# Performance work log

Hardware: AMD Instinct MI355X
Metric: run time of the kernel (lower is better)

The kernel has to match this reference:

```python
"""Hybrid decoder trunk: 4 interleaved layers (MLA, RWKV-7, MLA, RWKV-7), each a single SiLU-gated mixer sub-layer with a 4-head memory cross-attention head group.

Inputs:  x (BATCH, SEQ, D_MODEL) float32, mem (BATCH, 256, D_MODEL) float32,
         positions (BATCH, SEQ) int32 plus per-layer parameters.
Output:  (BATCH, SEQ, D_MODEL) float32, after the final RMSNorm.
"""
import jax
import jax.numpy as jnp
from jax import lax

D_MODEL = 1024
BATCH = 4
SEQ = 8192
DEPTH = 4

N_MEM = 256
X_HEADS = 4
X_HEAD_DIM = 128
X_WIDTH = X_HEADS * X_HEAD_DIM
MLA_HEADS = 12
QK_NOPE = 128
QK_ROPE = 64
V_HEAD = 128
Q_LORA = 384
KV_LORA = 256
ROPE_THETA = 10000.0
MIX_WIDTH = MLA_HEADS * V_HEAD
INNER = MIX_WIDTH + X_WIDTH
RWKV_HEAD = 64
RWKV_HEADS = MIX_WIDTH // RWKV_HEAD
DECAY_LORA = 64
ICLR_LORA = 64
GN_EPS = 64e-5
NORM_EPS = 1e-6
Q_BLOCK = 128
N_MIXERS = 2
N_MLA = (DEPTH + 1) // 2
N_RWKV = DEPTH // 2
MLA_IN = Q_LORA + KV_LORA + QK_ROPE + X_WIDTH + INNER
RWKV_SHIFT = 3 * MIX_WIDTH + DECAY_LORA + ICLR_LORA
RWKV_IN = RWKV_SHIFT + X_WIDTH + INNER


def split_cols(u, sizes):
    out, start = [], 0
    for n in sizes:
        out.append(u[..., start:start + n])
        start += n
    return out


def rmsnorm(x, g):
    xf = x.astype(jnp.float32)
    y = xf * lax.rsqrt(jnp.mean(xf * xf, axis=-1, keepdims=True) + NORM_EPS)
    return (y * g.astype(jnp.float32)).astype(x.dtype)


def rope_tables(positions):
    inv_freq = ROPE_THETA ** (-jnp.arange(0, QK_ROPE, 2, dtype=jnp.float32) / QK_ROPE)
    ang = positions.astype(jnp.float32)[..., None] * inv_freq
    return jnp.cos(ang), jnp.sin(ang)


def apply_rope(x, cos, sin):
    cos = cos.astype(x.dtype)
    sin = sin.astype(x.dtype)
    x1, x2 = x[..., 0::2], x[..., 1::2]
    return jnp.stack([x1 * cos - x2 * sin, x1 * sin + x2 * cos], axis=-1).reshape(x.shape)


def causal_block_attention(q_nope, q_rope, k_nope, k_rope, v):
    B, S, H, _ = q_nope.shape
    n_blocks = S // Q_BLOCK
    scale = (QK_NOPE + QK_ROPE) ** -0.5
    key_idx = jnp.arange(S)

    def to_blocks(t):
        return jnp.moveaxis(t.reshape(B, n_blocks, Q_BLOCK, *t.shape[2:]), 1, 0)

    def one_block(args):
        qn, qr, blk = args
        s = (jnp.einsum('bqhd,bkhd->bhqk', qn, k_nope)
             + jnp.einsum('bqhr,bkr->bhqk', qr, k_rope)).astype(jnp.float32) * scale
        q_idx = blk * Q_BLOCK + jnp.arange(Q_BLOCK)
        s = jnp.where(key_idx[None, :] <= q_idx[:, None], s, -jnp.inf)
        p = jax.nn.softmax(s, axis=-1).astype(v.dtype)
        return jnp.einsum('bhqk,bkhd->bqhd', p, v)

    out = lax.map(one_block, (to_blocks(q_nope), to_blocks(q_rope), jnp.arange(n_blocks)))
    return jnp.moveaxis(out, 0, 1).reshape(B, S, H * V_HEAD)


def mla_mixer(c_q, c_kv, k_rope_raw, cos, sin, q_norm_g, kv_norm_g, w_uq, w_ukv):
    B, S, _ = c_q.shape
    q = (rmsnorm(c_q, q_norm_g) @ w_uq).reshape(B, S, MLA_HEADS, QK_NOPE + QK_ROPE)
    q_nope = q[..., :QK_NOPE]
    q_rope = apply_rope(q[..., QK_NOPE:], cos[:, :, None, :], sin[:, :, None, :])
    kv = (rmsnorm(c_kv, kv_norm_g) @ w_ukv).reshape(B, S, MLA_HEADS, QK_NOPE + V_HEAD)
    k_nope, v = kv[..., :QK_NOPE], kv[..., QK_NOPE:]
    k_rope = apply_rope(k_rope_raw, cos, sin)
    return causal_block_attention(q_nope, q_rope, k_nope, k_rope, v)


def rwkv7_scan(r, w, k, v, kk, a):
    B, S, H, N = r.shape

    def step(state, inp):
        r_t, w_t, k_t, v_t, kk_t, a_t = inp
        sa = jnp.einsum('bhvk,bhk->bhv', state, -kk_t)
        state = (state * w_t[:, :, None, :]
                 + sa[..., None] * (kk_t * a_t)[:, :, None, :]
                 + v_t[..., None] * k_t[:, :, None, :])
        return state, jnp.einsum('bhvk,bhk->bhv', state, r_t)

    xs = tuple(jnp.moveaxis(t, 1, 0) for t in (r, w, k, v, kk, a))
    _, y = lax.scan(step, jnp.zeros((B, H, N, N), jnp.float32), xs)
    return jnp.moveaxis(y, 0, 1)


def rwkv7_mixer(u_shift, mu, w0, w2, a0, a2, k_k, k_a, r_k, gn_w, gn_b):
    B, S, _ = u_shift.shape
    f32 = jnp.float32
    u = u_shift.astype(f32)
    u_prev = jnp.pad(u[:, :-1], ((0, 0), (1, 0), (0, 0)))
    u = u + (u_prev - u) * mu.astype(f32)
    r, k, v, wd, ad = split_cols(u, (MIX_WIDTH, MIX_WIDTH, MIX_WIDTH, DECAY_LORA, ICLR_LORA))
    w = -jax.nn.softplus(-(w0.astype(f32) + jnp.tanh(wd) @ w2.astype(f32))) - 0.5
    decay = jnp.exp(-jnp.exp(w))
    a = jax.nn.sigmoid(a0.astype(f32) + ad @ a2.astype(f32))

    def heads(t):
        return t.reshape(B, S, RWKV_HEADS, RWKV_HEAD)

    kk = heads(k * k_k.astype(f32))
    kk = kk / jnp.maximum(jnp.linalg.norm(kk, axis=-1, keepdims=True), 1e-12)
    k = k * (1.0 + (a - 1.0) * k_a.astype(f32))
    r, decay, k, v, a = heads(r), heads(decay), heads(k), heads(v), heads(a)
    y = rwkv7_scan(r, decay, k, v, kk, a)
    mean = jnp.mean(y, axis=-1, keepdims=True)
    var = jnp.mean(jnp.square(y - mean), axis=-1, keepdims=True)
    y = (y - mean) * lax.rsqrt(var + GN_EPS)
    y = y * gn_w.astype(f32).reshape(RWKV_HEADS, RWKV_HEAD) + gn_b.astype(f32).reshape(RWKV_HEADS, RWKV_HEAD)
    bonus = jnp.sum(r * k * r_k.astype(f32).reshape(RWKV_HEADS, RWKV_HEAD), axis=-1, keepdims=True) * v
    return (y + bonus).reshape(B, S, MIX_WIDTH).astype(u_shift.dtype)


def memory_attention(q, mem_k, mem_v):
    B, S = q.shape[:2]
    s = jnp.einsum('bshd,bmhd->bhsm', q, mem_k).astype(jnp.float32) * X_HEAD_DIM ** -0.5
    p = jax.nn.softmax(s, axis=-1).astype(mem_v.dtype)
    return jnp.einsum('bhsm,bmhd->bshd', p, mem_v).reshape(B, S, X_WIDTH)


def setup_inputs(seed: int = 0) -> dict:
    key = jax.random.key(seed)
    ks = iter(jax.random.split(key, 32))

    def nrm(shape, scale):
        return scale * jax.random.normal(next(ks), shape, jnp.float32)

    def gain(shape):
        return 1.0 + nrm(shape, 0.02)

    def unif(shape, lo, hi):
        return jax.random.uniform(next(ks), shape, jnp.float32, lo, hi)

    x = nrm((BATCH, SEQ, D_MODEL), 1.0)
    mem = nrm((BATCH, N_MEM, D_MODEL), 1.0)
    offset = jax.random.randint(next(ks), (BATCH, 1), 0, 4096, dtype=jnp.int32)
    positions = (offset + jnp.arange(SEQ, dtype=jnp.int32)[None, :]).astype(jnp.int32)
    return {
        'x': x,
        'mem': mem,
        'positions': positions,
        'norm_g': gain((DEPTH, D_MODEL)),
        'mem_norm_g': gain((DEPTH, D_MODEL)),
        'w_mem_kv': nrm((DEPTH, D_MODEL, 2 * X_WIDTH), D_MODEL ** -0.5),
        'w_in_mla': nrm((N_MLA, D_MODEL, MLA_IN), D_MODEL ** -0.5),
        'mla_q_norm_g': gain((N_MLA, Q_LORA)),
        'mla_kv_norm_g': gain((N_MLA, KV_LORA)),
        'mla_w_uq': nrm((N_MLA, Q_LORA, MLA_HEADS * (QK_NOPE + QK_ROPE)), Q_LORA ** -0.5),
        'mla_w_ukv': nrm((N_MLA, KV_LORA, MLA_HEADS * (QK_NOPE + V_HEAD)), KV_LORA ** -0.5),
        'w_in_rwkv': nrm((N_RWKV, D_MODEL, RWKV_IN), D_MODEL ** -0.5),
        'rwkv_mu': unif((N_RWKV, RWKV_SHIFT), 0.0, 1.0),
        'rwkv_w0': unif((N_RWKV, MIX_WIDTH), -6.0, -1.0),
        'rwkv_w2': nrm((N_RWKV, DECAY_LORA, MIX_WIDTH), 0.1 * DECAY_LORA ** -0.5),
        'rwkv_a0': nrm((N_RWKV, MIX_WIDTH), 0.1),
        'rwkv_a2': nrm((N_RWKV, ICLR_LORA, MIX_WIDTH), 0.1 * ICLR_LORA ** -0.5),
        'rwkv_k_k': 0.85 + nrm((N_RWKV, MIX_WIDTH), 0.02),
        'rwkv_k_a': gain((N_RWKV, MIX_WIDTH)),
        'rwkv_r_k': nrm((N_RWKV, MIX_WIDTH), 0.1),
        'rwkv_gn_w': gain((N_RWKV, MIX_WIDTH)),
        'rwkv_gn_b': nrm((N_RWKV, MIX_WIDTH), 0.02),
        'w_out': nrm((DEPTH, INNER, D_MODEL), INNER ** -0.5),
        'final_g': gain((D_MODEL,)),
    }


def reference(x, mem, positions, norm_g, mem_norm_g, w_mem_kv, w_in_mla, mla_q_norm_g,
              mla_kv_norm_g, mla_w_uq, mla_w_ukv, w_in_rwkv, rwkv_mu, rwkv_w0, rwkv_w2,
              rwkv_a0, rwkv_a2, rwkv_k_k, rwkv_k_a, rwkv_r_k, rwkv_gn_w, rwkv_gn_b,
              w_out, final_g):
    B, S, _ = x.shape
    M = mem.shape[1]
    cos, sin = rope_tables(positions)
    for i in range(DEPTH):
        h = rmsnorm(x, norm_g[i])
        m = rmsnorm(mem, mem_norm_g[i])
        mem_k, mem_v = split_cols(m @ w_mem_kv[i], (X_WIDTH, X_WIDTH))
        mem_k = mem_k.reshape(B, M, X_HEADS, X_HEAD_DIM)
        mem_v = mem_v.reshape(B, M, X_HEADS, X_HEAD_DIM)
        j = i // N_MIXERS
        if i % N_MIXERS == 0:
            u = h @ w_in_mla[j]
            c_q, c_kv, k_rope_raw, q_mem, gate = split_cols(
                u, (Q_LORA, KV_LORA, QK_ROPE, X_WIDTH, INNER))
            mix = mla_mixer(c_q, c_kv, k_rope_raw, cos, sin, mla_q_norm_g[j],
                            mla_kv_norm_g[j], mla_w_uq[j], mla_w_ukv[j])
        else:
            u = h @ w_in_rwkv[j]
            u_shift, q_mem, gate = split_cols(u, (RWKV_SHIFT, X_WIDTH, INNER))
            mix = rwkv7_mixer(u_shift, rwkv_mu[j], rwkv_w0[j], rwkv_w2[j], rwkv_a0[j],
                              rwkv_a2[j], rwkv_k_k[j], rwkv_k_a[j], rwkv_r_k[j],
                              rwkv_gn_w[j], rwkv_gn_b[j])
        mem_out = memory_attention(q_mem.reshape(B, S, X_HEADS, X_HEAD_DIM), mem_k, mem_v)
        y = jnp.concatenate([mix, mem_out], axis=-1) * jax.nn.silu(gate)
        x = x + y @ w_out[i]
    return rmsnorm(x, final_g)
```

## Files before the change

kernel.hip:

```cpp
#include <hip/hip_runtime.h>
#include <hip/hip_cooperative_groups.h>
#include <cstdio>
#include <cstring>
namespace cg = cooperative_groups;

#define PROBE_MASK 0
#ifndef MULTI_LAUNCH
#define MULTI_LAUNCH 0
#endif

#define DI __device__ __forceinline__
typedef unsigned short u16;
typedef __attribute__((ext_vector_type(8))) short bf16x8;
typedef __attribute__((ext_vector_type(16))) float f32x16;
typedef __attribute__((ext_vector_type(2))) __bf16 bf2_t;
typedef __attribute__((ext_vector_type(2))) float f2_t;
typedef __attribute__((ext_vector_type(4))) unsigned u32x4;
typedef __attribute__((ext_vector_type(2))) unsigned u32x2;
#define MFMA32(a, b, c) __builtin_amdgcn_mfma_f32_32x32x16_bf16((a), (b), (c), 0, 0, 0)

constexpr int SEQ = 8192, TC = 16384;
constexpr int LDU_M = 3264, LDU_R = 7296;
constexpr int M_CQ = 0, M_CKV = 384, M_KR = 640, M_QM = 704, M_GATE = 1216;
constexpr int R_R = 0, R_K = 1536, R_V = 3072, R_WD = 4608, R_AD = 4672, R_QM = 4736, R_GATE = 5248;
constexpr int SHIFTW = 4736;

constexpr size_t OFF_WT_MEMKV = 0;
constexpr size_t OFF_WT_INMLA = OFF_WT_MEMKV + 4ull * 1024 * 1024 * 2;
constexpr size_t OFF_WT_UQ    = OFF_WT_INMLA + 2ull * 3328 * 1024 * 2;
constexpr size_t OFF_WT_UKV   = OFF_WT_UQ + 2ull * 2304 * 384 * 2;
constexpr size_t OFF_WT_INRW  = OFF_WT_UKV + 2ull * 3072 * 256 * 2;
constexpr size_t OFF_WT_OUT   = OFF_WT_INRW + 2ull * 7296 * 1024 * 2;
constexpr size_t OFF_MEMH     = OFF_WT_OUT + 4ull * 1024 * 2048 * 2;
constexpr size_t OFF_MEMK     = OFF_MEMH + 4ull * 1024 * 1024 * 2;
constexpr size_t OFF_MEMVT    = OFF_MEMK + 4ull * 4 * 4 * 256 * 128 * 2;
constexpr size_t OFF_COS      = OFF_MEMVT + 4ull * 4 * 4 * 256 * 128 * 2;
constexpr size_t OFF_SIN      = OFF_COS + 32768ull * 32 * 4;
constexpr size_t OFF_CNT      = OFF_SIN + 32768ull * 32 * 4;
constexpr size_t OFF_STATE    = OFF_CNT + 256;
constexpr size_t OFF_BND      = OFF_STATE + 96ull * 4096 * 4;
constexpr size_t OFF_H        = OFF_BND + 4ull * 4736 * 2 + 128;
constexpr size_t OFF_R        = OFF_H + 16384ull * 1024 * 2;
constexpr size_t OFF_U        = OFF_R;
constexpr size_t OFF_Q        = OFF_R + 16384ull * 3264 * 2;
constexpr size_t OFF_K        = OFF_Q + 2ull * 12 * 8192 * 192 * 2;
constexpr size_t OFF_VT       = OFF_K + 2ull * 12 * 8192 * 192 * 2;
constexpr size_t OFF_YR       = OFF_R + 16384ull * 7296 * 2;
constexpr size_t OFF_BV       = OFF_YR + 16384ull * 1536 * 2;
constexpr size_t OFF_ST       = OFF_BV + 16384ull * 1536 * 2;
constexpr size_t OFF_BS       = OFF_ST + 16384ull * 24 * 4 * 4;
constexpr size_t WS_NEED      = OFF_BS + 16384ull * 24 * 4;

constexpr int SMEM_BYTES = 110592;

struct Params {
  const float *x, *mem; const int* pos;
  const float *norm_g, *mem_norm_g, *w_mem_kv, *w_in_mla, *q_norm_g, *kv_norm_g, *w_uq, *w_ukv, *w_in_rwkv;
  const float *mu, *w0, *w2, *a0, *a2, *k_k, *k_a, *r_k, *gn_w, *gn_b, *w_out, *final_g;
  float* out; char* ws;
};

DI int otid() { int t = threadIdx.x; asm volatile("" : "+v"(t)); return t; }
DI float bf2f(unsigned v) { return __uint_as_float(v << 16); }
DI unsigned pack2(float a, float b) { f2_t v = {a, b}; bf2_t r = __builtin_convertvector(v, bf2_t); return __builtin_bit_cast(unsigned, r); }
DI u16 f2bf(float a) { return (u16)(pack2(a, 0.f) & 0xffffu); }
DI float ex2(float x) { return __builtin_amdgcn_exp2f(x); }
DI float fexp(float x) { return __builtin_amdgcn_exp2f(x * 1.4426950408889634f); }
DI float frcp(float x) { return __builtin_amdgcn_rcpf(x); }
DI float silu(float g) { return g * frcp(1.f + fexp(-g)); }
DI float wave_sum(float v) { for (int o = 32; o > 0; o >>= 1) v += __shfl_xor(v, o); return v; }
DI int crow(int reg, int h) { return (reg & 3) + 8 * (reg >> 2) + 4 * h; }
DI float dppf(float x, const int ctrl_sel) {
  int xi;
  if (ctrl_sel == 0) xi = __builtin_amdgcn_update_dpp(0, __float_as_int(x), 0xB1, 0xf, 0xf, true);
  else if (ctrl_sel == 1) xi = __builtin_amdgcn_update_dpp(0, __float_as_int(x), 0x4E, 0xf, 0xf, true);
  else xi = __builtin_amdgcn_update_dpp(0, __float_as_int(x), 0x141, 0xf, 0xf, true);
  return __int_as_float(xi);
}
DI float red4(float x) { x += dppf(x, 0); x += dppf(x, 1); return x; }
DI float red8(float x) { x += dppf(x, 0); x += dppf(x, 1); x += dppf(x, 2); return x; }
DI int gtok(bool rw, int c, int lr) { return rw ? ((lr >> 12) * 8192 + c * 4096 + (lr & 4095)) : (c * 16384 + lr); }
DI void unpack8(const uint4& v, float* f) {
  f[0] = bf2f(v.x & 0xffffu); f[1] = bf2f(v.x >> 16); f[2] = bf2f(v.y & 0xffffu); f[3] = bf2f(v.y >> 16);
  f[4] = bf2f(v.z & 0xffffu); f[5] = bf2f(v.z >> 16); f[6] = bf2f(v.w & 0xffffu); f[7] = bf2f(v.w >> 16);
}
DI uint4 pack8(const float* f) { uint4 v; v.x = pack2(f[0], f[1]); v.y = pack2(f[2], f[3]); v.z = pack2(f[4], f[5]); v.w = pack2(f[6], f[7]); return v; }

DI void transpose_tile(const float* __restrict__ src, u16* __restrict__ dst, int K, int N, int tk, int tn, int drow, float* tile) {
  const int tid = otid();
  __syncthreads();
#pragma unroll
  for (int i = 0; i < 4; ++i) {
    int kr = (tid >> 4) + 16 * i, nc = (tid & 15) * 4;
    float4 v = *(const float4*)(src + (size_t)(tk * 64 + kr) * N + tn * 64 + nc);
    tile[kr * 65 + nc] = v.x; tile[kr * 65 + nc + 1] = v.y; tile[kr * 65 + nc + 2] = v.z; tile[kr * 65 + nc + 3] = v.w;
  }
  __syncthreads();
#pragma unroll
  for (int i = 0; i < 2; ++i) {
    int n = (tid >> 3) + 32 * i, kc = (tid & 7) * 8;
    float f[8];
#pragma unroll
    for (int e = 0; e < 8; ++e) f[e] = tile[(kc + e) * 65 + n];
    *(uint4*)(dst + (size_t)(drow + n) * K + tk * 64 + kc) = pack8(f);
  }
}

DI void rms_row_bf16(const float* __restrict__ src, const float* __restrict__ g, u16* __restrict__ dst, int lane) {
  float4 v[4]; float ss = 0.f;
#pragma unroll
  for (int i = 0; i < 4; ++i) { v[i] = *(const float4*)(src + i * 256 + lane * 4); ss += v[i].x * v[i].x + v[i].y * v[i].y + v[i].z * v[i].z + v[i].w * v[i].w; }
  ss = wave_sum(ss);
  float rs = rsqrtf(ss * (1.f / 1024.f) + 1e-6f);
#pragma unroll
  for (int i = 0; i < 4; ++i) {
    float4 gg = *(const float4*)(g + i * 256 + lane * 4);
    uint2 o; o.x = pack2(v[i].x * rs * gg.x, v[i].y * rs * gg.y); o.y = pack2(v[i].z * rs * gg.z, v[i].w * rs * gg.w);
    *(uint2*)(dst + i * 256 + lane * 4) = o;
  }
}

DI void phase_prep(const Params& p, char* smem) {
  const int tid = otid(), G = gridDim.x, bid = blockIdx.x;
  char* ws = p.ws;
  if (bid == 0 && tid < 64) ((int*)(ws + OFF_CNT))[tid] = 0;
  float* tile = (float*)smem;
  for (int g0 = bid; g0 < 9168; g0 += G) {
    int g = g0;
    const float* src = nullptr; u16* dst = nullptr; int K = 0, N = 0; size_t dstr = 0; bool ukv = false;
    if (g < 1024) { src = p.w_mem_kv; dst = (u16*)(ws + OFF_WT_MEMKV); K = 1024; N = 1024; dstr = 1024ull * 1024; }
    else if ((g -= 1024) < 1632) { src = p.w_in_mla; dst = (u16*)(ws + OFF_WT_INMLA); K = 1024; N = 3264; dstr = 3328ull * 1024; }
    else if ((g -= 1632) < 432) { src = p.w_uq; dst = (u16*)(ws + OFF_WT_UQ); K = 384; N = 2304; dstr = 2304ull * 384; }
    else if ((g -= 432) < 384) { src = p.w_ukv; dst = (u16*)(ws + OFF_WT_UKV); K = 256; N = 3072; dstr = 3072ull * 256; ukv = true; }
    else if ((g -= 384) < 3648) { src = p.w_in_rwkv; dst = (u16*)(ws + OFF_WT_INRW); K = 1024; N = 7296; dstr = 7296ull * 1024; }
    else { g -= 3648; src = p.w_out; dst = (u16*)(ws + OFF_WT_OUT); K = 2048; N = 1024; dstr = 1024ull * 2048; }
    int ntn = N >> 6, per = (K >> 6) * ntn;
    int m = g / per, t = g - m * per;
    int tk = t / ntn, tn = t - tk * ntn;
    int drow = tn * 64;
    if (ukv) { const int hd = drow >> 8, dd = drow & 255; drow = (dd < 128) ? (hd * 128 + dd) : (1536 + hd * 128 + dd - 128); }
    transpose_tile(src + (size_t)m * K * N, dst + (size_t)m * dstr, K, N, tk, tn, drow, tile);
  }
  for (int i = bid * 256 + tid; i < 2 * 64 * 1024 / 8; i += G * 256) {
    int m = i / (64 * 1024 / 8), r = i - m * (64 * 1024 / 8);
    uint4 z; z.x = z.y = z.z = z.w = 0u;
    *(uint4*)((u16*)(ws + OFF_WT_INMLA) + (size_t)m * 3328 * 1024 + 3264ull * 1024 + (size_t)r * 8) = z;
  }
  float* cs = (float*)(ws + OFF_COS); float* sn = (float*)(ws + OFF_SIN);
  for (int i = bid * 256 + tid; i < 32768 * 32; i += G * 256) {
    int tk = i >> 5, pi = i & 31;
    float inv_freq = (float)exp2(-(double)(2 * pi) / 64.0 * 13.287712379549449);
    float ang = (float)p.pos[tk] * inv_freq;
    double rev = (double)ang * 0.15915494309189535;
    float fr = (float)(rev - rint(rev));
    cs[i] = __builtin_amdgcn_cosf(fr); sn[i] = __builtin_amdgcn_sinf(fr);
  }
  const int w = tid >> 6, lane = tid & 63;
  for (int row = bid * 4 + w; row < 4096; row += G * 4) {
    int L = row >> 10, m = row & 1023;
    rms_row_bf16(p.mem + (size_t)m * 1024, p.mem_norm_g + L * 1024, (u16*)(ws + OFF_MEMH) + (size_t)row * 1024, lane);
  }
}

DI void phase_norm(const Params& p, int L, int c) {
  const int tid = otid(), w = tid >> 6, lane = tid & 63;
  const bool rw = L & 1;
  const float* xs = (L == 0) ? p.x : p.out;
  u16* H = (u16*)(p.ws + OFF_H);
  for (int lr = blockIdx.x * 4 + w; lr < TC; lr += gridDim.x * 4) {
    int gt = gtok(rw, c, lr);
    rms_row_bf16(xs + (size_t)gt * 1024, p.norm_g + L * 1024, H + (size_t)lr * 1024, lane);
  }
}

DI void phase_final_norm(const Params& p) {
  const int tid = otid(), w = tid >> 6, lane = tid & 63;
  for (int row = blockIdx.x * 4 + w; row < 32768; row += gridDim.x * 4) {
    float* xr = p.out + (size_t)row * 1024;
    float4 v[4]; float ss = 0.f;
#pragma unroll
    for (int i = 0; i < 4; ++i) { v[i] = *(const float4*)(xr + i * 256 + lane * 4); ss += v[i].x * v[i].x + v[i].y * v[i].y + v[i].z * v[i].z + v[i].w * v[i].w; }
    ss = wave_sum(ss);
    float rs = rsqrtf(ss * (1.f / 1024.f) + 1e-6f);
#pragma unroll
    for (int i = 0; i < 4; ++i) {
      float4 gg = *(const float4*)(p.final_g + i * 256 + lane * 4);
      float4 o; o.x = v[i].x * rs * gg.x; o.y = v[i].y * rs * gg.y; o.z = v[i].z * rs * gg.z; o.w = v[i].w * rs * gg.w;
      *(float4*)(xr + i * 256 + lane * 4) = o;
    }
  }
}

template <int TJ, bool SWAP, class Epi>
DI void gemm_phase(const u16* __restrict__ A, size_t strideAz, int lda, const u16* __restrict__ Bt, size_t strideBz, int ldb,
                   int Z, int Mt, int Nt, int GM, int K, char* smem, const Epi& epi) {
  constexpr int BN = 64 * TJ;
  constexpr int NB = BN / 32;
  const int tid = otid(), w = tid >> 6, lane = tid & 63, r = lane & 31, h = lane >> 5;
  const int wm = w >> 1, wn = w & 1;
  u16* As = (u16*)smem;
  u16* Bs = As + 2 * 256 * 72;
  const int G = gridDim.x, per = Mt * Nt, total = Z * per;
  const int lrow = tid >> 3, lcc = (tid & 7) * 8;
  const int nk = K >> 6;
  for (int base = 0; base < total; base += G) {
    const int t = blockIdx.x;
    const int q = base + (((G & 7) == 0) ? ((t & 7) * (G >> 3) + (t >> 3)) : t);
    if (q >= total) continue;
    const int z = q / per, qq = q - z * per;
    const int grp = qq / (GM * Nt), within = qq - grp * GM * Nt;
    const int mt = grp * GM + (within % GM), nt = within / GM;
    const u16* Ag = A + z * strideAz + (size_t)(mt * 256 + lrow) * lda + lcc;
    const u16* Bg = Bt + z * strideBz + (size_t)(nt * BN + lrow) * ldb + lcc;
    u32x4 ra[2][8], rb[2][NB];
    f32x16 acc[4][TJ];
#pragma unroll
    for (int i = 0; i < 4; ++i)
#pragma unroll
      for (int j = 0; j < TJ; ++j)
#pragma unroll
        for (int e = 0; e < 16; ++e) acc[i][j][e] = 0.f;
    __syncthreads();
#pragma unroll
    for (int u = 0; u < 2; ++u) {
#pragma unroll
      for (int i = 0; i < 8; ++i) ra[u][i] = *(const u32x4*)(Ag + (size_t)(32 * i) * lda + u * 64);
#pragma unroll
      for (int i = 0; i < NB; ++i) rb[u][i] = *(const u32x4*)(Bg + (size_t)(32 * i) * ldb + u * 64);
    }
#pragma unroll
    for (int i = 0; i < 8; ++i) *(u32x4*)(As + (lrow + 32 * i) * 72 + lcc) = ra[0][i];
#pragma unroll
    for (int i = 0; i < NB; ++i) *(u32x4*)(Bs + (lrow + 32 * i) * 72 + lcc) = rb[0][i];
    __syncthreads();
    for (int kt2 = 0; kt2 < nk; kt2 += 2) {
#pragma unroll
      for (int u = 0; u < 2; ++u) {
        const int kt = kt2 + u;
        if (kt + 2 < nk) {
#pragma unroll
          for (int i = 0; i < 8; ++i) ra[u][i] = *(const u32x4*)(Ag + (size_t)(32 * i) * lda + (kt + 2) * 64);
#pragma unroll
          for (int i = 0; i < NB; ++i) rb[u][i] = *(const u32x4*)(Bg + (size_t)(32 * i) * ldb + (kt + 2) * 64);
        }
        __builtin_amdgcn_sched_barrier(0);
        const u16* as = As + u * 256 * 72 + (128 * wm + r) * 72 + 8 * h;
        const u16* bs = Bs + u * BN * 72 + (32 * TJ * wn + r) * 72 + 8 * h;
#pragma unroll
        for (int ks = 0; ks < 4; ++ks) {
          bf16x8 af[4], bfr[TJ];
#pragma unroll
          for (int i = 0; i < 4; ++i) af[i] = *(const bf16x8*)(as + (32 * i) * 72 + 16 * ks);
#pragma unroll
          for (int j = 0; j < TJ; ++j) bfr[j] = *(const bf16x8*)(bs + (32 * j) * 72 + 16 * ks);
#pragma unroll
          for (int i = 0; i < 4; ++i)
#pragma unroll
            for (int j = 0; j < TJ; ++j) acc[i][j] = SWAP ? MFMA32(bfr[j], af[i], acc[i][j]) : MFMA32(af[i], bfr[j], acc[i][j]);
        }
        __builtin_amdgcn_sched_barrier(0);
        if (kt + 1 < nk) {
          u16* ad = As + (u ^ 1) * 256 * 72; u16* bd = Bs + (u ^ 1) * BN * 72;
#pragma unroll
          for (int i = 0; i < 8; ++i) *(u32x4*)(ad + (lrow + 32 * i) * 72 + lcc) = ra[u ^ 1][i];
#pragma unroll
          for (int i = 0; i < NB; ++i) *(u32x4*)(bd + (lrow + 32 * i) * 72 + lcc) = rb[u ^ 1][i];
        }
        __syncthreads();
      }
    }
#pragma unroll
    for (int i = 0; i < 4; ++i)
#pragma unroll
      for (int j = 0; j < TJ; ++j) {
        if (SWAP) epi(z, mt * 256 + 128 * wm + 32 * i + r, nt * BN + 32 * TJ * wn + 32 * j, h, acc[i][j]);
        else epi(z, mt * 256 + 128 * wm + 32 * i, nt * BN + 32 * TJ * wn + 32 * j + r, h, acc[i][j]);
      }
  }
}

struct EpiStoreBf16 {
  u16* C; int ldc; int ncols; bool dry;
  DI void operator()(int z, int row, int colbase, int h, const f32x16& a) const {
    if (dry) return;
#pragma unroll
    for (int g = 0; g < 4; ++g) {
      const int col = colbase + 8 * g + 4 * h;
      if (col < ncols) {
        u32x2 pk = {pack2(a[4 * g], a[4 * g + 1]), pack2(a[4 * g + 2], a[4 * g + 3])};
        *(u32x2*)(C + (size_t)row * ldc + col) = pk;
      }
    }
  }
};
struct EpiResid {
  const float* xin; float* xout; bool rw; int c; bool dry;
  DI void operator()(int z, int row, int colbase, int h, const f32x16& a) const {
    if (dry) return;
    const size_t o = (size_t)gtok(rw, c, row) * 1024 + colbase + 4 * h;
#pragma unroll
    for (int g = 0; g < 4; ++g) {
      float4 v = *(const float4*)(xin + o + 8 * g);
      v.x += a[4 * g]; v.y += a[4 * g + 1]; v.z += a[4 * g + 2]; v.w += a[4 * g + 3];
      *(float4*)(xout + o + 8 * g) = v;
    }
  }
};
struct EpiUQ {
  u16* Q; const float* cs; const float* sn; int c; bool dry;
  DI void operator()(int z, int row, int colbase, int h, const f32x16& a) const {
    if (dry) return;
    const int head = colbase / 192, db = colbase - head * 192;
    const int lb = row >> 13, s = row & 8191;
    u16* qp = Q + ((size_t)(lb * 12 + head) * 8192 + s) * 192 + db + 4 * h;
    const size_t ti = (size_t)(c * 16384 + row) * 32;
#pragma unroll
    for (int g = 0; g < 4; ++g) {
      float v0 = a[4 * g], v1 = a[4 * g + 1], v2 = a[4 * g + 2], v3 = a[4 * g + 3];
      if (db >= 128) {
        const int pi = (db - 128 + 8 * g + 4 * h) >> 1;
        const float2 cc = *(const float2*)(cs + ti + pi), ss = *(const float2*)(sn + ti + pi);
        const float o0 = v0 * cc.x - v1 * ss.x, o1 = v0 * ss.x + v1 * cc.x;
        const float o2 = v2 * cc.y - v3 * ss.y, o3 = v2 * ss.y + v3 * cc.y;
        v0 = o0; v1 = o1; v2 = o2; v3 = o3;
      }
      u32x2 pk = {pack2(v0, v1), pack2(v2, v3)};
      *(u32x2*)(qp + 8 * g) = pk;
    }
  }
};
struct EpiUK {
  u16* Kb; bool dry;
  DI void operator()(int z, int row, int colbase, int h, const f32x16& a) const {
    if (dry) return;
    const int head = colbase >> 7, db = colbase & 127;
    const int lb = row >> 13, s = row & 8191;
    u16* kp = Kb + ((size_t)(lb * 12 + head) * 8192 + s) * 192 + db + 4 * h;
#pragma unroll
    for (int g = 0; g < 4; ++g) {
      u32x2 pk = {pack2(a[4 * g], a[4 * g + 1]), pack2(a[4 * g + 2], a[4 * g + 3])};
      *(u32x2*)(kp + 8 * g) = pk;
    }
  }
};
struct EpiUV {
  u16* Vt; bool dry;
  DI void operator()(int z, int rowbase, int col, int h, const f32x16& a) const {
    if (dry) return;
    const int head = col >> 7, d = col & 127;
#pragma unroll
    for (int g = 0; g < 4; ++g) {
      int lr = rowbase + 8 * g + 4 * h; int lb = lr >> 13, s = lr & 8191;
      u32x2 pk = {pack2(a[4 * g], a[4 * g + 1]), pack2(a[4 * g + 2], a[4 * g + 3])};
      *(u32x2*)(Vt + ((size_t)(lb * 12 + head) * 128 + d) * 8192 + s) = pk;
    }
  }
};
struct EpiMemKV {
  u16* MK; u16* MVt;
  DI void operator()(int z, int rowbase, int col, int h, const f32x16& a) const {
    if (col < 512) {
      const int xh = col >> 7, d = col & 127;
#pragma unroll
      for (int e = 0; e < 16; ++e) {
        int m = rowbase + crow(e, h); int b = m >> 8, mi = m & 255;
        MK[((size_t)((z * 4 + b) * 4 + xh) * 256 + mi) * 128 + d] = f2bf(a[e]);
      }
    } else {
      const int n = col - 512, xh = n >> 7, d = n & 127;
#pragma unroll
      for (int g = 0; g < 4; ++g) {
        int m = rowbase + 8 * g + 4 * h; int b = m >> 8, mi = m & 255;
        uint2 pk; pk.x = pack2(a[4 * g], a[4 * g + 1]); pk.y = pack2(a[4 * g + 2], a[4 * g + 3]);
        *(uint2*)(MVt + ((size_t)((z * 4 + b) * 4 + xh) * 128 + d) * 256 + mi) = pk;
      }
    }
  }
};

DI void phase_kvprep(const Params& p, int L, int c) {
  const int tid = otid(), w = tid >> 6, lane = tid & 63;
  const int j = L >> 1;
  u16* U = (u16*)(p.ws + OFF_U); u16* Kb = (u16*)(p.ws + OFF_K);
  const float* cs = (const float*)(p.ws + OFF_COS); const float* sn = (const float*)(p.ws + OFF_SIN);
  for (int lr = blockIdx.x * 4 + w; lr < TC; lr += gridDim.x * 4) {
    u16* row = U + (size_t)lr * LDU_M;
    float fq[8], fk[8]; float sq = 0.f, sk = 0.f;
    if (lane < 48) { uint4 v = *(const uint4*)(row + M_CQ + lane * 8); unpack8(v, fq);
#pragma unroll
      for (int e = 0; e < 8; ++e) sq += fq[e] * fq[e]; }
    if (lane < 32) { uint4 v = *(const uint4*)(row + M_CKV + lane * 8); unpack8(v, fk);
#pragma unroll
      for (int e = 0; e < 8; ++e) sk += fk[e] * fk[e]; }
    sq = wave_sum(sq); sk = wave_sum(sk);
    float rq = rsqrtf(sq * (1.f / 384.f) + 1e-6f), rk = rsqrtf(sk * (1.f / 256.f) + 1e-6f);
    if (lane < 48) {
      const float* g = p.q_norm_g + j * 384 + lane * 8;
#pragma unroll
      for (int e = 0; e < 8; ++e) fq[e] = fq[e] * rq * g[e];
      *(uint4*)(row + M_CQ + lane * 8) = pack8(fq);
    }
    if (lane < 32) {
      const float* g = p.kv_norm_g + j * 256 + lane * 8;
#pragma unroll
      for (int e = 0; e < 8; ++e) fk[e] = fk[e] * rk * g[e];
      *(uint4*)(row + M_CKV + lane * 8) = pack8(fk);
    }
    if (lane < 8) {
      float f[8], o[8]; uint4 v = *(const uint4*)(row + M_KR + lane * 8); unpack8(v, f);
      int gt = c * 16384 + lr;
#pragma unroll
      for (int i = 0; i < 4; ++i) {
        float cc = cs[gt * 32 + lane * 4 + i], ss = sn[gt * 32 + lane * 4 + i];
        o[2 * i] = f[2 * i] * cc - f[2 * i + 1] * ss; o[2 * i + 1] = f[2 * i] * ss + f[2 * i + 1] * cc;
      }
      uint4 pk = pack8(o);
      int lb = lr >> 13, s = lr & 8191;
#pragma unroll
      for (int hd = 0; hd < 12; ++hd) *(uint4*)(Kb + ((size_t)(lb * 12 + hd) * 8192 + s) * 192 + 128 + lane * 8) = pk;
    }
  }
}

template <int DQK>
DI void attn_item(const u16* __restrict__ Qp, int ldq, const u16* __restrict__ Kp, const u16* __restrict__ Vtp, int ldv,
                  int nkt, int q0, bool causal, float c, u16* Yp, int ldy, char* smem, bool dry) {
  constexpr int KLD = DQK + 8;
  constexpr int NKC = DQK * 64 / 8 / 256;
  constexpr int NKS = DQK / 16;
  constexpr int CPR = DQK / 8;
  u16* Ks = (u16*)smem;
  u16* Vs = Ks + 64 * KLD;
  const int tid = otid(), w = tid >> 6, lane = tid & 63, r = lane & 31, h = lane >> 5;
  bf16x8 qf[NKS];
  {
    const u16* qrow = Qp + (size_t)(32 * w + r) * ldq + 8 * h;
#pragma unroll
    for (int ks = 0; ks < NKS; ++ks) qf[ks] = *(const bf16x8*)(qrow + 16 * ks);
  }
  f32x16 o[4];
#pragma unroll
  for (int dt = 0; dt < 4; ++dt)
#pragma unroll
    for (int e = 0; e < 16; ++e) o[dt][e] = 0.f;
  float m = -INFINITY, l = 0.f;
  u32x4 kst[NKC], vst[4];
  const int vd = tid >> 3, vc8 = tid & 7;
  {
#pragma unroll
    for (int i = 0; i < NKC; ++i) kst[i] = *(const u32x4*)(Kp + (size_t)(tid + 256 * i) * 8);
#pragma unroll
    for (int i = 0; i < 4; ++i) vst[i] = *(const u32x4*)(Vtp + (size_t)(vd + 32 * i) * ldv + vc8 * 8);
  }
  const int qmin = q0 + 32 * w;
  for (int kt = 0; kt < nkt; ++kt) {
    __syncthreads();
#pragma unroll
    for (int i = 0; i < NKC; ++i) { int id = tid + 256 * i; int row = id / CPR, cc = id - row * CPR; *(u32x4*)(Ks + row * KLD + cc * 8) = kst[i]; }
#pragma unroll
    for (int i = 0; i < 4; ++i) {
      u16* dst = Vs + (vd + 32 * i) * 72 + 16 * (vc8 >> 1) + 4 * (vc8 & 1);
      u32x2 lo = {vst[i].x, vst[i].y}, hi = {vst[i].z, vst[i].w};
      *(u32x2*)dst = lo; *(u32x2*)(dst + 8) = hi;
    }
    __syncthreads();
    if (kt + 1 < nkt) {
      const u16* kg = Kp + (size_t)(kt + 1) * 64 * DQK;
#pragma unroll
      for (int i = 0; i < NKC; ++i) kst[i] = *(const u32x4*)(kg + (size_t)(tid + 256 * i) * 8);
#pragma unroll
      for (int i = 0; i < 4; ++i) vst[i] = *(const u32x4*)(Vtp + (size_t)(vd + 32 * i) * ldv + (kt + 1) * 64 + vc8 * 8);
    }
    if (causal && kt * 64 > qmin + 31) continue;
    f32x16 s0, s1;
#pragma unroll
    for (int e = 0; e < 16; ++e) { s0[e] = 0.f; s1[e] = 0.f; }
    {
      const u16* k0 = Ks + r * KLD + 8 * h;
#pragma unroll
      for (int ks = 0; ks < NKS; ++ks) {
        bf16x8 a0 = *(const bf16x8*)(k0 + 16 * ks), a1 = *(const bf16x8*)(k0 + 32 * KLD + 16 * ks);
        s0 = MFMA32(a0, qf[ks], s0); s1 = MFMA32(a1, qf[ks], s1);
      }
    }
    if (causal && kt * 64 + 63 > qmin) {
      const int qi = qmin + r;
#pragma unroll
      for (int e = 0; e < 16; ++e) {
        int key = kt * 64 + crow(e, h);
        if (key > qi) s0[e] = -INFINITY;
        if (key + 32 > qi) s1[e] = -INFINITY;
      }
    }
    float mx = fmaxf(s0[0], s1[0]);
#pragma unroll
    for (int e = 1; e < 16; ++e) mx = fmaxf(mx, fmaxf(s0[e], s1[e]));
    mx = fmaxf(mx, __shfl_xor(mx, 32));
    if (__builtin_amdgcn_ballot_w64((mx - m) * c > 8.f) != 0ull) {
      const float mn = fmaxf(m, mx);
      const float alpha = ex2((m - mn) * c);
      m = mn;
      l *= alpha;
#pragma unroll
      for (int dt = 0; dt < 4; ++dt)
#pragma unroll
        for (int e = 0; e < 16; ++e) o[dt][e] *= alpha;
    }
    const float mc = m * c;
    float ps = 0.f;
#pragma unroll
    for (int e = 0; e < 16; ++e) { s0[e] = ex2(fmaf(s0[e], c, -mc)); s1[e] = ex2(fmaf(s1[e], c, -mc)); ps += s0[e] + s1[e]; }
    l += ps;
// ... 200 lines not shown
      const float inv = 1.f / fmaxf(sqrtf(ssq), 1e-12f);
      float nk[8], bb[8];
#pragma unroll
      for (int e = 0; e < 8; ++e) { float kn = kk[e] * inv; nk[e] = -kn; bb[e] = kn * av[e]; }
      float* pa = PA + tt * 320 + cs * 8;
      *(float4*)(pa) = make_float4(dec[0], dec[1], dec[2], dec[3]); *(float4*)(pa + 4) = make_float4(dec[4], dec[5], dec[6], dec[7]);
      *(float4*)(pa + 64) = make_float4(nk[0], nk[1], nk[2], nk[3]); *(float4*)(pa + 68) = make_float4(nk[4], nk[5], nk[6], nk[7]);
      *(float4*)(pa + 128) = make_float4(bb[0], bb[1], bb[2], bb[3]); *(float4*)(pa + 132) = make_float4(bb[4], bb[5], bb[6], bb[7]);
      *(float4*)(pa + 192) = make_float4(kp[0], kp[1], kp[2], kp[3]); *(float4*)(pa + 196) = make_float4(kp[4], kp[5], kp[6], kp[7]);
      *(float4*)(pa + 256) = make_float4(rm[0], rm[1], rm[2], rm[3]); *(float4*)(pa + 260) = make_float4(rm[4], rm[5], rm[6], rm[7]);
      if (cs == 0) BON[tt] = bon;
    }
    __syncthreads();
    if (tc + 1 < 128) load_raw(tc + 1);
    {
      const float* pa0 = PA + ks * 8;
      const float* vs0 = Vst + row32;
      float4 d0 = *(const float4*)(pa0), d1 = *(const float4*)(pa0 + 4);
      float4 n0 = *(const float4*)(pa0 + 64), n1 = *(const float4*)(pa0 + 68);
      float4 b0 = *(const float4*)(pa0 + 128), b1 = *(const float4*)(pa0 + 132);
      float4 k0 = *(const float4*)(pa0 + 192), k1 = *(const float4*)(pa0 + 196);
      float4 r0 = *(const float4*)(pa0 + 256), r1 = *(const float4*)(pa0 + 260);
      float vv = vs0[0];
#pragma unroll 2
      for (int t = 0; t < 32; ++t) {
        const float* pa = pa0 + (t + 1) * 320;
        const float4 xd0 = *(const float4*)(pa), xd1 = *(const float4*)(pa + 4);
        const float4 xn0 = *(const float4*)(pa + 64), xn1 = *(const float4*)(pa + 68);
        const float4 xb0 = *(const float4*)(pa + 128), xb1 = *(const float4*)(pa + 132);
        const float4 xk0 = *(const float4*)(pa + 192), xk1 = *(const float4*)(pa + 196);
        const float4 xr0 = *(const float4*)(pa + 256), xr1 = *(const float4*)(pa + 260);
        const float xvv = vs0[(t + 1) * 32];
        __builtin_amdgcn_sched_barrier(0);
        float sa0 = S[0] * n0.x, sa1 = S[1] * n0.y;
        sa0 = fmaf(S[2], n0.z, sa0); sa1 = fmaf(S[3], n0.w, sa1);
        sa0 = fmaf(S[4], n1.x, sa0); sa1 = fmaf(S[5], n1.y, sa1);
        sa0 = fmaf(S[6], n1.z, sa0); sa1 = fmaf(S[7], n1.w, sa1);
        float sa = red8(sa0 + sa1);
        S[0] = fmaf(sa, b0.x, fmaf(S[0], d0.x, vv * k0.x)); S[1] = fmaf(sa, b0.y, fmaf(S[1], d0.y, vv * k0.y));
        S[2] = fmaf(sa, b0.z, fmaf(S[2], d0.z, vv * k0.z)); S[3] = fmaf(sa, b0.w, fmaf(S[3], d0.w, vv * k0.w));
        S[4] = fmaf(sa, b1.x, fmaf(S[4], d1.x, vv * k1.x)); S[5] = fmaf(sa, b1.y, fmaf(S[5], d1.y, vv * k1.y));
        S[6] = fmaf(sa, b1.z, fmaf(S[6], d1.z, vv * k1.z)); S[7] = fmaf(sa, b1.w, fmaf(S[7], d1.w, vv * k1.w));
        float y0 = S[0] * r0.x, y1 = S[1] * r0.y;
        y0 = fmaf(S[2], r0.z, y0); y1 = fmaf(S[3], r0.w, y1);
        y0 = fmaf(S[4], r1.x, y0); y1 = fmaf(S[5], r1.y, y1);
        y0 = fmaf(S[6], r1.z, y0); y1 = fmaf(S[7], r1.w, y1);
        float y = red8(y0 + y1);
        if (ks == 0) Yst[t * 32 + row32] = y;
        __builtin_amdgcn_sched_barrier(0);
        d0 = xd0; d1 = xd1; n0 = xn0; n1 = xn1; b0 = xb0; b1 = xb1; k0 = xk0; k1 = xk1; r0 = xr0; r1 = xr1; vv = xvv;
      }
    }
    __syncthreads();
    {
      const int c4 = cs & 3;
      float y8[8], v8[8];
      float4 t0 = *(const float4*)(Yst + tt * 32 + c4 * 8), t1 = *(const float4*)(Yst + tt * 32 + c4 * 8 + 4);
      y8[0] = t0.x; y8[1] = t0.y; y8[2] = t0.z; y8[3] = t0.w; y8[4] = t1.x; y8[5] = t1.y; y8[6] = t1.z; y8[7] = t1.w;
      float sm = 0.f, sq = 0.f;
#pragma unroll
      for (int e = 0; e < 8; ++e) { sm += y8[e]; sq += y8[e] * y8[e]; }
      sm = red4(sm); sq = red4(sq);
      const float bon = BON[tt];
      t0 = *(const float4*)(Vst + tt * 32 + c4 * 8); t1 = *(const float4*)(Vst + tt * 32 + c4 * 8 + 4);
      v8[0] = t0.x * bon; v8[1] = t0.y * bon; v8[2] = t0.z * bon; v8[3] = t0.w * bon; v8[4] = t1.x * bon; v8[5] = t1.y * bon; v8[6] = t1.z * bon; v8[7] = t1.w * bon;
      if (cs < 4 && !dry) {
        const size_t o = (size_t)lr * 1536 + head * 64 + 32 * half + cs * 8;
        *(uint4*)(YR + o) = pack8(y8);
        *(uint4*)(BV + o) = pack8(v8);
        if (cs == 0) {
          float* stp = ST + ((size_t)(lr * 24 + head) * 2 + half) * 2;
          stp[0] = sm; stp[1] = sq;
        }
      }
    }
  }
  if (c == 0 && !dry) {
    float* sp = STATE + ((size_t)((b * 24 + head) * 64 + 32 * half + row32)) * 64 + 8 * ks;
#pragma unroll
    for (int i = 0; i < 8; ++i) sp[i] = S[i];
  }
}

DI void phase_scan(const Params& p, int L, int c, char* smem, int* s_item, bool dry) {
  for (int item = blockIdx.x; item < 192; item += gridDim.x) scan_item(p, L, c, item, smem, dry);
  int* cnt = (int*)(p.ws + OFF_CNT) + (L * 2 + c) + (dry ? 8 : 0);
  for (;;) {
    __syncthreads();
    if (otid() == 0) *s_item = atomicAdd(cnt, 1);
    __syncthreads();
    const int item = *s_item;
    if (item >= 512) break;
    memattn_item(p, L, c, item, smem, dry);
  }
}

DI void phase_finalize(const Params& p, int L, int c) {
  const int j = L >> 1;
  u16* U = (u16*)(p.ws + OFF_U);
  const u16* YR = (const u16*)(p.ws + OFF_YR); const u16* BV = (const u16*)(p.ws + OFF_BV);
  const float* ST = (const float*)(p.ws + OFF_ST);
  const int G = gridDim.x;
  for (int idx = blockIdx.x * 256 + otid(); idx < TC * 192; idx += G * 256) {
    const int lr = idx / 192, c8 = idx - lr * 192, ch0 = c8 * 8, head = ch0 >> 6;
    const float4 st = *(const float4*)(ST + (size_t)(lr * 24 + head) * 4);
    const float mean = (st.x + st.z) * (1.f / 64.f);
    const float var = (st.y + st.w) * (1.f / 64.f) - mean * mean;
    const float rstd = rsqrtf(fmaxf(var, 0.f) + 64e-5f);
    float y[8], bv[8], g[8], o[8];
    unpack8(*(const uint4*)(YR + (size_t)lr * 1536 + ch0), y);
    unpack8(*(const uint4*)(BV + (size_t)lr * 1536 + ch0), bv);
    u16* gp = U + (size_t)lr * LDU_R + R_GATE + ch0;
    unpack8(*(const uint4*)gp, g);
    const float* gw = p.gn_w + j * 1536 + ch0; const float* gb = p.gn_b + j * 1536 + ch0;
#pragma unroll
    for (int e = 0; e < 8; ++e) o[e] = ((y[e] - mean) * rstd * gw[e] + gb[e] + bv[e]) * silu(g[e]);
    *(uint4*)gp = pack8(o);
  }
  if (c == 0) {
    u16* BND = (u16*)(p.ws + OFF_BND);
    for (int idx = blockIdx.x * 256 + otid(); idx < 4 * (SHIFTW / 8); idx += G * 256) {
      const int b = idx / (SHIFTW / 8), cc = idx - b * (SHIFTW / 8);
      *(uint4*)(BND + (size_t)b * SHIFTW + cc * 8) = *(const uint4*)(U + (size_t)(b * 4096 + 4095) * LDU_R + cc * 8);
    }
  }
}

enum { PH_PREP = 0, PH_NORM, PH_GEMM_IN, PH_KVPREP, PH_GEMM_UP, PH_ATTN, PH_SCAN, PH_FINALIZE, PH_GEMM_OUT, PH_FINAL };
constexpr int NSTEPS = 46;

DI void decode_step(int step, int& ph, int& L, int& c) {
  if (step == 0) { ph = PH_PREP; L = 0; c = 0; return; }
  if (step == NSTEPS - 1) { ph = PH_FINAL; L = 0; c = 0; return; }
  int s = step - 1;
  int pr = s / 22, rem = s - pr * 22;
  if (rem < 12) {
    L = 2 * pr; c = rem / 6; int k = rem - c * 6;
    ph = (k == 0) ? PH_NORM : (k == 1) ? PH_GEMM_IN : (k == 2) ? PH_KVPREP : (k == 3) ? PH_GEMM_UP : (k == 4) ? PH_ATTN : PH_GEMM_OUT;
  } else {
    rem -= 12; L = 2 * pr + 1; c = rem / 5; int k = rem - c * 5;
    ph = (k == 0) ? PH_NORM : (k == 1) ? PH_GEMM_IN : (k == 2) ? PH_SCAN : (k == 3) ? PH_FINALIZE : PH_GEMM_OUT;
  }
}

DI void run_step(const Params& p, int ph, int L, int c, char* smem, int* s_item, bool dry) {
  char* ws = p.ws;
  const bool rw = L & 1;
  const int j = L >> 1;
  switch (ph) {
    case PH_PREP: phase_prep(p, smem); break;
    case PH_NORM:
      phase_norm(p, L, c);
      if (L == 0 && c == 0) {
        EpiMemKV epi{(u16*)(ws + OFF_MEMK), (u16*)(ws + OFF_MEMVT)};
        gemm_phase<2, false>((const u16*)(ws + OFF_MEMH), 1024ull * 1024, 1024, (const u16*)(ws + OFF_WT_MEMKV), 1024ull * 1024, 1024, 4, 4, 8, 4, 1024, smem, epi);
      }
      break;
    case PH_GEMM_IN:
      if (!rw) {
        EpiStoreBf16 epi{(u16*)(ws + OFF_U), LDU_M, LDU_M, dry};
        gemm_phase<2, true>((const u16*)(ws + OFF_H), 0, 1024, (const u16*)(ws + OFF_WT_INMLA) + (size_t)j * 3328 * 1024, 0, 1024, 1, 64, 26, 8, 1024, smem, epi);
      } else {
        EpiStoreBf16 epi{(u16*)(ws + OFF_U), LDU_R, LDU_R, dry};
        gemm_phase<2, true>((const u16*)(ws + OFF_H), 0, 1024, (const u16*)(ws + OFF_WT_INRW) + (size_t)j * 7296 * 1024, 0, 1024, 1, 64, 57, 8, 1024, smem, epi);
      }
      break;
    case PH_KVPREP: phase_kvprep(p, L, c); break;
    case PH_GEMM_UP: {
      EpiUQ e1{(u16*)(ws + OFF_Q), (const float*)(ws + OFF_COS), (const float*)(ws + OFF_SIN), c, dry};
      gemm_phase<2, true>((const u16*)(ws + OFF_U) + M_CQ, 0, LDU_M, (const u16*)(ws + OFF_WT_UQ) + (size_t)j * 2304 * 384, 0, 384, 1, 64, 18, 8, 384, smem, e1);
      EpiUK e2{(u16*)(ws + OFF_K), dry};
      gemm_phase<2, true>((const u16*)(ws + OFF_U) + M_CKV, 0, LDU_M, (const u16*)(ws + OFF_WT_UKV) + (size_t)j * 3072 * 256, 0, 256, 1, 64, 12, 8, 256, smem, e2);
      EpiUV e3{(u16*)(ws + OFF_VT), dry};
      gemm_phase<2, false>((const u16*)(ws + OFF_U) + M_CKV, 0, LDU_M, (const u16*)(ws + OFF_WT_UKV) + (size_t)j * 3072 * 256 + 1536ull * 256, 0, 256, 1, 64, 12, 8, 256, smem, e3);
    } break;
    case PH_ATTN: phase_attn(p, L, c, smem, s_item, dry); break;
    case PH_SCAN: phase_scan(p, L, c, smem, s_item, dry); break;
    case PH_FINALIZE: phase_finalize(p, L, c); break;
    case PH_GEMM_OUT: {
      EpiResid epi{(L == 0) ? p.x : (const float*)p.out, p.out, rw, c, dry};
      gemm_phase<2, true>((const u16*)(ws + OFF_U) + (rw ? R_GATE : M_GATE), 0, rw ? LDU_R : LDU_M, (const u16*)(ws + OFF_WT_OUT) + (size_t)L * 1024 * 2048, 0, 2048,
                 1, 64, 8, 8, 2048, smem, epi);
    } break;
    case PH_FINAL: phase_final_norm(p); break;
  }
}

__global__ void __launch_bounds__(256, 1) hybrid_megakernel(Params p, int s_lo, int s_hi, int coop, int probe_mask) {
  __shared__ __attribute__((aligned(16))) char smem[SMEM_BYTES];
  __shared__ int s_item;
  for (int st = s_lo; st < s_hi; ++st) {
    int ph, L, c;
    decode_step(st, ph, L, c);
    for (int rep = ((probe_mask >> ph) & 1) ? 0 : 1; rep < 2; ++rep) {
      run_step(p, ph, L, c, smem, &s_item, rep == 0);
      if (coop && (rep == 0 || st + 1 < s_hi)) cg::this_grid().sync();
    }
  }
}

extern "C" void kernel_launch(void* const* d_in, const int* in_sizes, int n_in, void* d_out, int out_size, void* d_ws, size_t ws_size,
                              hipStream_t stream) {
  if (ws_size < WS_NEED) { fprintf(stderr, "workspace too small: %zu < %zu\n", ws_size, (size_t)WS_NEED); return; }
  Params p;
  memset(&p, 0, sizeof(p));
  p.x = (const float*)d_in[0]; p.mem = (const float*)d_in[1]; p.pos = (const int*)d_in[2];
  p.norm_g = (const float*)d_in[3]; p.mem_norm_g = (const float*)d_in[4]; p.w_mem_kv = (const float*)d_in[5];
  p.w_in_mla = (const float*)d_in[6]; p.q_norm_g = (const float*)d_in[7]; p.kv_norm_g = (const float*)d_in[8];
  p.w_uq = (const float*)d_in[9]; p.w_ukv = (const float*)d_in[10]; p.w_in_rwkv = (const float*)d_in[11];
  p.mu = (const float*)d_in[12]; p.w0 = (const float*)d_in[13]; p.w2 = (const float*)d_in[14]; p.a0 = (const float*)d_in[15];
  p.a2 = (const float*)d_in[16]; p.k_k = (const float*)d_in[17]; p.k_a = (const float*)d_in[18]; p.r_k = (const float*)d_in[19];
  p.gn_w = (const float*)d_in[20]; p.gn_b = (const float*)d_in[21]; p.w_out = (const float*)d_in[22]; p.final_g = (const float*)d_in[23];
  p.out = (float*)d_out; p.ws = (char*)d_ws;
  static int grid_blocks = 0;
  if (!grid_blocks) {
    int dev = 0, cus = 0, per_cu = 0;
    hipGetDevice(&dev);
    hipDeviceGetAttribute(&cus, hipDeviceAttributeMultiprocessorCount, dev);
    hipOccupancyMaxActiveBlocksPerMultiprocessor(&per_cu, hybrid_megakernel, 256, 0);
    if (per_cu > 2) per_cu = 2;
    if (per_cu < 1) per_cu = 1;
    grid_blocks = cus * per_cu;
  }
#if MULTI_LAUNCH
  for (int s = 0; s < NSTEPS; ++s) hipLaunchKernelGGL(hybrid_megakernel, dim3(grid_blocks), dim3(256), 0, stream, p, s, s + 1, 0, 0);
#else
  int s_lo = 0, s_hi = NSTEPS, coop = 1, probe_mask = PROBE_MASK;
  void* args[] = {&p, &s_lo, &s_hi, &coop, &probe_mask};
  hipError_t e = hipLaunchCooperativeKernel((void*)hybrid_megakernel, dim3(grid_blocks), dim3(256), args, 0, stream);
  if (e != hipSuccess) fprintf(stderr, "cooperative launch failed: %s (grid %d)\n", hipGetErrorString(e), grid_blocks);
#endif
}
```

Baseline: 14.34 ms.

## Replace cooperative grid sync with custom atomic barrier and restructure GEMM pipeline

Replaces cg::this_grid().sync() with a hand-written epoch-counter atomic barrier in workspace memory, reset by a memset before launch, to cut grid-synchronisation overhead between the many megakernel phases. The GEMM main loop is also restructured. It now uses a single register staging buffer instead of two, double-buffers the LDS fragment reads across k-substeps, and interleaves the LDS store and next global prefetch after the first MFMA substep, to improve overlap and lower register pressure. Probe macros (HYP1/HYP2/EXTRA_SYNCS) are added but disabled. The barrier has a spin-count timeout that could silently break correctness under stalls.

```diff
diff --git a/kernel.hip b/kernel.hip
--- a/kernel.hip
+++ b/kernel.hip
@@ -5,6 +5,9 @@
 namespace cg = cooperative_groups;
 
 #define PROBE_MASK 0
+#define EXTRA_SYNCS 0
+#define HYP1 0
+#define HYP2 0
 #ifndef MULTI_LAUNCH
 #define MULTI_LAUNCH 0
 #endif
@@ -37,7 +40,8 @@
 constexpr size_t OFF_COS      = OFF_MEMVT + 4ull * 4 * 4 * 256 * 128 * 2;
 constexpr size_t OFF_SIN      = OFF_COS + 32768ull * 32 * 4;
 constexpr size_t OFF_CNT      = OFF_SIN + 32768ull * 32 * 4;
-constexpr size_t OFF_STATE    = OFF_CNT + 256;
+constexpr size_t OFF_BAR      = OFF_CNT + 256;
+constexpr size_t OFF_STATE    = OFF_BAR + 256;
 constexpr size_t OFF_BND      = OFF_STATE + 96ull * 4096 * 4;
 constexpr size_t OFF_H        = OFF_BND + 4ull * 4736 * 2 + 128;
 constexpr size_t OFF_R        = OFF_H + 16384ull * 1024 * 2;
@@ -210,9 +214,10 @@
     const int z = q / per, qq = q - z * per;
     const int grp = qq / (GM * Nt), within = qq - grp * GM * Nt;
     const int mt = grp * GM + (within % GM), nt = within / GM;
-    const u16* Ag = A + z * strideAz + (size_t)(mt * 256 + lrow) * lda + lcc;
-    const u16* Bg = Bt + z * strideBz + (size_t)(nt * BN + lrow) * ldb + lcc;
-    u32x4 ra[2][8], rb[2][NB];
+    const int mta = (HYP1 && epi.dry) ? 0 : mt, nta = (HYP1 && epi.dry) ? 0 : nt;
+    const u16* Ag = A + z * strideAz + (size_t)(mta * 256 + lrow) * lda + lcc;
+    const u16* Bg = Bt + z * strideBz + (size_t)(nta * BN + lrow) * ldb + lcc;
+    u32x4 ra[8], rb[NB];
     f32x16 acc[4][TJ];
 #pragma unroll
     for (int i = 0; i < 4; ++i)
@@ -222,49 +227,59 @@
         for (int e = 0; e < 16; ++e) acc[i][j][e] = 0.f;
     __syncthreads();
 #pragma unroll
-    for (int u = 0; u < 2; ++u) {
-#pragma unroll
-      for (int i = 0; i < 8; ++i) ra[u][i] = *(const u32x4*)(Ag + (size_t)(32 * i) * lda + u * 64);
-#pragma unroll
-      for (int i = 0; i < NB; ++i) rb[u][i] = *(const u32x4*)(Bg + (size_t)(32 * i) * ldb + u * 64);
-    }
-#pragma unroll
-    for (int i = 0; i < 8; ++i) *(u32x4*)(As + (lrow + 32 * i) * 72 + lcc) = ra[0][i];
-#pragma unroll
-    for (int i = 0; i < NB; ++i) *(u32x4*)(Bs + (lrow + 32 * i) * 72 + lcc) = rb[0][i];
+    for (int i = 0; i < 8; ++i) ra[i] = *(const u32x4*)(Ag + (size_t)(32 * i) * lda);
+#pragma unroll
+    for (int i = 0; i < NB; ++i) rb[i] = *(const u32x4*)(Bg + (size_t)(32 * i) * ldb);
+#pragma unroll
+    for (int i = 0; i < 8; ++i) *(u32x4*)(As + (lrow + 32 * i) * 72 + lcc) = ra[i];
+#pragma unroll
+    for (int i = 0; i < NB; ++i) *(u32x4*)(Bs + (lrow + 32 * i) * 72 + lcc) = rb[i];
+#pragma unroll
+    for (int i = 0; i < 8; ++i) ra[i] = *(const u32x4*)(Ag + (size_t)(32 * i) * lda + 64);
+#pragma unroll
+    for (int i = 0; i < NB; ++i) rb[i] = *(const u32x4*)(Bg + (size_t)(32 * i) * ldb + 64);
     __syncthreads();
     for (int kt2 = 0; kt2 < nk; kt2 += 2) {
 #pragma unroll
       for (int u = 0; u < 2; ++u) {
         const int kt = kt2 + u;
-        if (kt + 2 < nk) {
-#pragma unroll
-          for (int i = 0; i < 8; ++i) ra[u][i] = *(const u32x4*)(Ag + (size_t)(32 * i) * lda + (kt + 2) * 64);
-#pragma unroll
-          for (int i = 0; i < NB; ++i) rb[u][i] = *(const u32x4*)(Bg + (size_t)(32 * i) * ldb + (kt + 2) * 64);
-        }
-        __builtin_amdgcn_sched_barrier(0);
         const u16* as = As + u * 256 * 72 + (128 * wm + r) * 72 + 8 * h;
         const u16* bs = Bs + u * BN * 72 + (32 * TJ * wn + r) * 72 + 8 * h;
+        bf16x8 af[2][4], bfr[2][TJ];
+#pragma unroll
+        for (int i = 0; i < 4; ++i) af[0][i] = *(const bf16x8*)(as + (32 * i) * 72);
+#pragma unroll
+        for (int j = 0; j < TJ; ++j) bfr[0][j] = *(const bf16x8*)(bs + (32 * j) * 72);
 #pragma unroll
         for (int ks = 0; ks < 4; ++ks) {
-          bf16x8 af[4], bfr[TJ];
-#pragma unroll
-          for (int i = 0; i < 4; ++i) af[i] = *(const bf16x8*)(as + (32 * i) * 72 + 16 * ks);
-#pragma unroll
-          for (int j = 0; j < TJ; ++j) bfr[j] = *(const bf16x8*)(bs + (32 * j) * 72 + 16 * ks);
+          if (ks < 3) {
+#pragma unroll
+            for (int i = 0; i < 4; ++i) af[(ks + 1) & 1][i] = *(const bf16x8*)(as + (32 * i) * 72 + 16 * (ks + 1));
+#pragma unroll
+            for (int j = 0; j < TJ; ++j) bfr[(ks + 1) & 1][j] = *(const bf16x8*)(bs + (32 * j) * 72 + 16 * (ks + 1));
+          }
+          __builtin_amdgcn_sched_barrier(0);
 #pragma unroll
           for (int i = 0; i < 4; ++i)
 #pragma unroll
-            for (int j = 0; j < TJ; ++j) acc[i][j] = SWAP ? MFMA32(bfr[j], af[i], acc[i][j]) : MFMA32(af[i], bfr[j], acc[i][j]);
-        }
-        __builtin_amdgcn_sched_barrier(0);
-        if (kt + 1 < nk) {
-          u16* ad = As + (u ^ 1) * 256 * 72; u16* bd = Bs + (u ^ 1) * BN * 72;
-#pragma unroll
-          for (int i = 0; i < 8; ++i) *(u32x4*)(ad + (lrow + 32 * i) * 72 + lcc) = ra[u ^ 1][i];
-#pragma unroll
-          for (int i = 0; i < NB; ++i) *(u32x4*)(bd + (lrow + 32 * i) * 72 + lcc) = rb[u ^ 1][i];
+            for (int j = 0; j < TJ; ++j)
+              acc[i][j] = SWAP ? MFMA32(bfr[ks & 1][j], af[ks & 1][i], acc[i][j]) : MFMA32(af[ks & 1][i], bfr[ks & 1][j], acc[i][j]);
+          if (ks == 0 && !(HYP2 && epi.dry)) {
+            if (kt + 1 < nk) {
+              u16* ad = As + (u ^ 1) * 256 * 72; u16* bd = Bs + (u ^ 1) * BN * 72;
+#pragma unroll
+              for (int i = 0; i < 8; ++i) *(u32x4*)(ad + (lrow + 32 * i) * 72 + lcc) = ra[i];
+#pragma unroll
+              for (int i = 0; i < NB; ++i) *(u32x4*)(bd + (lrow + 32 * i) * 72 + lcc) = rb[i];
+            }
+            if (kt + 2 < nk) {
+#pragma unroll
+              for (int i = 0; i < 8; ++i) ra[i] = *(const u32x4*)(Ag + (size_t)(32 * i) * lda + (kt + 2) * 64);
+#pragma unroll
+              for (int i = 0; i < NB; ++i) rb[i] = *(const u32x4*)(Bg + (size_t)(32 * i) * ldb + (kt + 2) * 64);
+            }
+          }
+          __builtin_amdgcn_sched_barrier(0);
         }
         __syncthreads();
       }
@@ -357,7 +372,7 @@
   }
 };
 struct EpiMemKV {
-  u16* MK; u16* MVt;
+  u16* MK; u16* MVt; bool dry;
   DI void operator()(int z, int rowbase, int col, int h, const f32x16& a) const {
     if (col < 512) {
       const int xh = col >> 7, d = col & 127;
@@ -864,7 +879,7 @@
     case PH_NORM:
       phase_norm(p, L, c);
       if (L == 0 && c == 0) {
-        EpiMemKV epi{(u16*)(ws + OFF_MEMK), (u16*)(ws + OFF_MEMVT)};
+        EpiMemKV epi{(u16*)(ws + OFF_MEMK), (u16*)(ws + OFF_MEMVT), false};
         gemm_phase<2, false>((const u16*)(ws + OFF_MEMH), 1024ull * 1024, 1024, (const u16*)(ws + OFF_WT_MEMKV), 1024ull * 1024, 1024, 4, 4, 8, 4, 1024, smem, epi);
       }
       break;
@@ -898,15 +913,38 @@
   }
 }
 
+DI void grid_barrier(unsigned* bar, unsigned& epoch) {
+  __syncthreads();
+  ++epoch;
+  if (threadIdx.x == 0) {
+    __builtin_amdgcn_fence(__ATOMIC_RELEASE, "agent");
+    asm volatile("s_waitcnt vmcnt(0)" ::: "memory");
+    const unsigned target = epoch * gridDim.x;
+    __hip_atomic_fetch_add(bar, 1u, __ATOMIC_RELAXED, __HIP_MEMORY_SCOPE_AGENT);
+    unsigned spins = 0;
+    while (__hip_atomic_load(bar, __ATOMIC_RELAXED, __HIP_MEMORY_SCOPE_AGENT) < target) {
+      __builtin_amdgcn_s_sleep(2);
+      if (++spins > (1u << 22)) break;
+    }
+    __builtin_amdgcn_fence(__ATOMIC_ACQUIRE, "agent");
+    asm volatile("s_waitcnt vmcnt(0)" ::: "memory");
+  }
+  __syncthreads();
+}
+
 __global__ void __launch_bounds__(256, 1) hybrid_megakernel(Params p, int s_lo, int s_hi, int coop, int probe_mask) {
   __shared__ __attribute__((aligned(16))) char smem[SMEM_BYTES];
   __shared__ int s_item;
+  unsigned* bar = (unsigned*)(p.ws + OFF_BAR);
+  unsigned epoch = 0;
+  if (coop == 2) cg::this_grid().sync();
   for (int st = s_lo; st < s_hi; ++st) {
     int ph, L, c;
     decode_step(st, ph, L, c);
     for (int rep = ((probe_mask >> ph) & 1) ? 0 : 1; rep < 2; ++rep) {
       run_step(p, ph, L, c, smem, &s_item, rep == 0);
-      if (coop && (rep == 0 || st + 1 < s_hi)) cg::this_grid().sync();
+      if (coop && (rep == 0 || st + 1 < s_hi)) grid_barrier(bar, epoch);
+      if (coop) for (int xs = 0; xs < EXTRA_SYNCS; ++xs) grid_barrier(bar, epoch);
     }
   }
 }
@@ -939,6 +977,7 @@
 #else
   int s_lo = 0, s_hi = NSTEPS, coop = 1, probe_mask = PROBE_MASK;
   void* args[] = {&p, &s_lo, &s_hi, &coop, &probe_mask};
+  hipMemsetAsync((char*)d_ws + OFF_BAR, 0, 256, stream);
   hipError_t e = hipLaunchCooperativeKernel((void*)hybrid_megakernel, dim3(grid_blocks), dim3(256), args, 0, stream);
   if (e != hipSuccess) fprintf(stderr, "cooperative launch failed: %s (grid %d)\n", hipGetErrorString(e), grid_blocks);
 #endif
```

After: 13.81 ms. 3.7% less time.
